# Kernel optimization log

Measured on AMD Instinct MI355X. Metric: run time of the kernel, lower is better.

Reference implementation:

```python
"""Hybrid bidirectional encoder trunk (2 layers), applied with the same weights to two request batches.

Inputs:  x_prompt (BATCH, SEQ, D_MODEL), x_sample (DEC_BATCH, DEC_SEQ, D_MODEL), plus weights.
Outputs: (y_prompt (BATCH, SEQ, D_MODEL), y_sample (DEC_BATCH, DEC_SEQ, D_MODEL)).

Each layer: h += 1/2 SwiGLU(RMSNorm(h)); h += Mixer(RMSNorm(h)); h += 1/2 SwiGLU(RMSNorm(h)).
Even layers: Mixer = [A: dilated sliding-window attention (mixture of dilations, ALiBi) ||
                      B: GQA with per-head RMS-normed q/k and 2-D axial rotary positions],
             one combined input projection, outputs concatenated into one output projection.
Odd layers:  Mixer = C: windowed (+-128) GQA with a learned per-head sink logit and ALiBi.
Final RMSNorm.
"""
import jax, jax.numpy as jnp
from jax import lax
import numpy as np

D_MODEL = 1024
BATCH = 1
SEQ = 16384
DEPTH = 2
DEC_BATCH = 4
DEC_SEQ = 4096

HEAD_DIM = 64
GRID_W = 64
BLOCK = 128
D_FF = 2816
EPS = 1e-6
NEG = -1e30
A_HEADS = 8
A_BRANCHES = ((128, 1), (512, 4), (2048, 16))
B_Q_HEADS = 8
B_KV_HEADS = 2
ROPE_THETA = 10000.0
C_Q_HEADS = 16
C_KV_HEADS = 4
C_WINDOW = 128

N_EVEN = (DEPTH + 1) // 2
N_ODD = DEPTH // 2
A_W = A_HEADS * HEAD_DIM
BQ_W = B_Q_HEADS * HEAD_DIM
BKV_W = B_KV_HEADS * HEAD_DIM
AB_COLS = 3 * A_W + BQ_W + 2 * BKV_W
AB_OUT = A_W + BQ_W
CQ_W = C_Q_HEADS * HEAD_DIM
CKV_W = C_KV_HEADS * HEAD_DIM
C_COLS = CQ_W + 2 * CKV_W


def alibi_slopes(n):
    return jnp.asarray(2.0 ** (-8.0 * (np.arange(n) + 1) / n), dtype=jnp.float32)


def rmsnorm(x, g):
    xf = x.astype(jnp.float32)
    y = xf * lax.rsqrt(jnp.mean(xf * xf, axis=-1, keepdims=True) + EPS)
    return (y * g.astype(jnp.float32)).astype(x.dtype)


def swiglu(x, w1, w3, w2):
    return (jax.nn.silu(x @ w1) * (x @ w3)) @ w2


def dilated_attention(q, k, v, slopes):
    """q,k,v: (B,T,H,Dh). Each branch gathers keys at offsets d*j, |d*j| <= window/2.
    Branch outputs are combined weighted by their softmax denominators."""
    bsz, T, H, Dh = q.shape
    nb = T // BLOCK
    scale = Dh ** -0.5
    offsets = [np.arange(-(w // (2 * d)), w // (2 * d) + 1) * d for (w, d) in A_BRANCHES]
    qb = q.reshape(bsz, nb, BLOCK, H, Dh).swapaxes(0, 1)
    starts = jnp.arange(nb) * BLOCK

    def one_block(args):
        qblk, start = args
        qf = qblk.astype(jnp.float32) * scale
        qpos = start + jnp.arange(BLOCK)
        ms, ls, os_ = [], [], []
        for off in offsets:
            off_j = jnp.asarray(off, dtype=jnp.int32)
            idx = qpos[:, None] + off_j[None, :]
            valid = (idx >= 0) & (idx < T)
            idxc = jnp.clip(idx, 0, T - 1)
            kg = jnp.take(k, idxc, axis=1).astype(jnp.float32)
            vg = jnp.take(v, idxc, axis=1).astype(jnp.float32)
            s = jnp.einsum('bqhd,bqkhd->bhqk', qf, kg)
            s = s - slopes[:, None, None] * jnp.abs(off_j.astype(jnp.float32))[None, None, :]
            s = jnp.where(valid[None, None], s, NEG)
            m = jnp.max(s, axis=-1, keepdims=True)
            p = jnp.exp(s - m)
            l = jnp.sum(p, axis=-1, keepdims=True)
            o = jnp.einsum('bhqk,bqkhd->bhqd', p, vg) / l
            ms.append(m); ls.append(l); os_.append(o)
        m_all = jnp.stack(ms)
        wgt = jnp.exp(m_all - jnp.max(m_all, axis=0, keepdims=True)) * jnp.stack(ls)
        out = jnp.sum(wgt * jnp.stack(os_), axis=0) / jnp.sum(wgt, axis=0)
        return out.transpose(0, 2, 1, 3)

    out = lax.map(one_block, (qb, starts))
    return out.swapaxes(0, 1).reshape(bsz, T, H, Dh)


def axial_rope(T):
    rows = T // GRID_W
    row = jnp.repeat(jnp.arange(rows), GRID_W).astype(jnp.float32)
    col = jnp.tile(jnp.arange(GRID_W), rows).astype(jnp.float32)
    half = HEAD_DIM // 2
    freqs = ROPE_THETA ** (-jnp.arange(0, half, 2, dtype=jnp.float32) / half)
    ang = jnp.concatenate([row[:, None] * freqs, col[:, None] * freqs], axis=-1)
    return jnp.cos(ang)[:, None, :], jnp.sin(ang)[:, None, :]


def apply_rope(x, cos, sin):
    xf = x.astype(jnp.float32)
    x1, x2 = xf[..., 0::2], xf[..., 1::2]
    r = jnp.stack([x1 * cos - x2 * sin, x1 * sin + x2 * cos], axis=-1)
    return r.reshape(xf.shape)


def global_gqa(q, k, v):
    """q: (B,T,Hq,Dh) f32, k,v: (B,T,Hkv,Dh). Dense bidirectional, 128-query blocks."""
    bsz, T, Hq, Dh = q.shape
    Hkv = k.shape[2]
    G = Hq // Hkv
    nb = T // BLOCK
    scale = Dh ** -0.5
    kf = k.astype(jnp.float32)
    vf = v.astype(jnp.float32)
    qb = (q * scale).reshape(bsz, nb, BLOCK, Hkv, G, Dh).swapaxes(0, 1)

    def one_block(qblk):
        s = jnp.einsum('bqhgd,bkhd->bhgqk', qblk, kf)
        p = jax.nn.softmax(s, axis=-1)
        return jnp.einsum('bhgqk,bkhd->bqhgd', p, vf)

    out = lax.map(one_block, qb)
    return out.swapaxes(0, 1).reshape(bsz, T, Hq, Dh)


def banded_sink_gqa(q, k, v, sinks, slopes):
    """q: (B,T,Hq,Dh), k,v: (B,T,Hkv,Dh); |t-s| <= C_WINDOW, ALiBi, per-head sink logit."""
    bsz, T, Hq, Dh = q.shape
    Hkv = k.shape[2]
    G = Hq // Hkv
    nb = T // BLOCK
    scale = Dh ** -0.5
    qb = q.astype(jnp.float32).reshape(bsz, nb, BLOCK, Hkv, G, Dh) * scale

    def band(x):
        xp = jnp.pad(x.astype(jnp.float32), ((0, 0), (BLOCK, BLOCK), (0, 0), (0, 0)))
        xp = xp.reshape(bsz, nb + 2, BLOCK, Hkv, Dh)
        return jnp.concatenate([xp[:, :-2], xp[:, 1:-1], xp[:, 2:]], axis=2)

    kw, vw = band(k), band(v)
    rel = (jnp.arange(3 * BLOCK) - BLOCK)[None, :] - jnp.arange(BLOCK)[:, None]
    kpos = (jnp.arange(nb) * BLOCK)[:, None] + jnp.arange(3 * BLOCK)[None, :] - BLOCK
    valid = (jnp.abs(rel)[None] <= C_WINDOW) & ((kpos >= 0) & (kpos < T))[:, None, :]
    s = jnp.einsum('bnqhgd,bnkhd->bnhgqk', qb, kw)
    s = s - slopes.reshape(Hkv, G)[:, :, None, None] * jnp.abs(rel).astype(jnp.float32)
    s = jnp.where(valid[None, :, None, None], s, NEG)
    sk = sinks.astype(jnp.float32).reshape(Hkv, G)[:, :, None, None]
    m = jnp.maximum(jnp.max(s, axis=-1, keepdims=True), sk)
    p = jnp.exp(s - m)
    denom = jnp.sum(p, axis=-1, keepdims=True) + jnp.exp(sk - m)
    o = jnp.einsum('bnhgqk,bnkhd->bnqhgd', p / denom, vw)
    return o.reshape(bsz, T, Hq, Dh)


def mixer_ab(u, w_in, w_out, q_gain, k_gain):
    bsz, T, _ = u.shape
    proj = u @ w_in
    splits = list(np.cumsum([A_W, A_W, A_W, BQ_W, BKV_W]))
    aq, ak, av, bq, bk, bv = jnp.split(proj, splits, axis=-1)
    shp = lambda t, h: t.reshape(bsz, T, h, HEAD_DIM)
    a_out = dilated_attention(shp(aq, A_HEADS), shp(ak, A_HEADS), shp(av, A_HEADS), alibi_slopes(A_HEADS))
    cos, sin = axial_rope(T)
    bqh = apply_rope(rmsnorm(shp(bq, B_Q_HEADS), q_gain), cos, sin)
    bkh = apply_rope(rmsnorm(shp(bk, B_KV_HEADS), k_gain), cos, sin)
    b_out = global_gqa(bqh, bkh, shp(bv, B_KV_HEADS))
    cat = jnp.concatenate([a_out.reshape(bsz, T, A_W), b_out.reshape(bsz, T, BQ_W)], axis=-1).astype(u.dtype)
    return cat @ w_out


def mixer_c(u, w_in, w_out, sinks):
    bsz, T, _ = u.shape
    proj = u @ w_in
    cq, ck, cv = jnp.split(proj, [CQ_W, CQ_W + CKV_W], axis=-1)
    o = banded_sink_gqa(cq.reshape(bsz, T, C_Q_HEADS, HEAD_DIM), ck.reshape(bsz, T, C_KV_HEADS, HEAD_DIM),
                        cv.reshape(bsz, T, C_KV_HEADS, HEAD_DIM), sinks, alibi_slopes(C_Q_HEADS))
    return o.reshape(bsz, T, CQ_W).astype(u.dtype) @ w_out


def trunk(x, norm_g, ffn_w1, ffn_w3, ffn_w2, ab_w_in, ab_w_out, ab_q_gain, ab_k_gain,
          c_w_in, c_w_out, c_sink, final_g):
    h = x
    for layer in range(DEPTH):
        h = h + 0.5 * swiglu(rmsnorm(h, norm_g[layer, 0]), ffn_w1[layer, 0], ffn_w3[layer, 0], ffn_w2[layer, 0])
        u = rmsnorm(h, norm_g[layer, 1])
        i = layer // 2
        if layer % 2 == 0:
            h = h + mixer_ab(u, ab_w_in[i], ab_w_out[i], ab_q_gain[i], ab_k_gain[i])
        else:
            h = h + mixer_c(u, c_w_in[i], c_w_out[i], c_sink[i])
        h = h + 0.5 * swiglu(rmsnorm(h, norm_g[layer, 2]), ffn_w1[layer, 1], ffn_w3[layer, 1], ffn_w2[layer, 1])
    return rmsnorm(h, final_g)


def setup_inputs(seed: int = 0) -> dict:
    key = jax.random.key(seed)
    ks = jax.random.split(key, 16)
    f32 = jnp.float32
    nrm = lambda k, shape, fan_in: jax.random.normal(k, shape, f32) * (fan_in ** -0.5)
    return {
        "x_prompt": jax.random.normal(ks[0], (BATCH, SEQ, D_MODEL), f32),
        "x_sample": jax.random.normal(ks[1], (DEC_BATCH, DEC_SEQ, D_MODEL), f32),
        "norm_g": 1.0 + 0.01 * jax.random.normal(ks[2], (DEPTH, 3, D_MODEL), f32),
        "ffn_w1": nrm(ks[3], (DEPTH, 2, D_MODEL, D_FF), D_MODEL),
        "ffn_w3": nrm(ks[4], (DEPTH, 2, D_MODEL, D_FF), D_MODEL),
        "ffn_w2": nrm(ks[5], (DEPTH, 2, D_FF, D_MODEL), D_FF),
        "ab_w_in": nrm(ks[6], (N_EVEN, D_MODEL, AB_COLS), D_MODEL),
        "ab_w_out": nrm(ks[7], (N_EVEN, AB_OUT, D_MODEL), AB_OUT),
        "ab_q_gain": 1.0 + 0.01 * jax.random.normal(ks[8], (N_EVEN, HEAD_DIM), f32),
        "ab_k_gain": 1.0 + 0.01 * jax.random.normal(ks[9], (N_EVEN, HEAD_DIM), f32),
        "c_w_in": nrm(ks[10], (N_ODD, D_MODEL, C_COLS), D_MODEL),
        "c_w_out": nrm(ks[11], (N_ODD, CQ_W, D_MODEL), CQ_W),
        "c_sink": jax.random.normal(ks[12], (N_ODD, C_Q_HEADS), f32),
        "final_g": 1.0 + 0.01 * jax.random.normal(ks[13], (D_MODEL,), f32),
    }


def reference(x_prompt, x_sample, norm_g, ffn_w1, ffn_w3, ffn_w2, ab_w_in, ab_w_out, ab_q_gain, ab_k_gain,
              c_w_in, c_w_out, c_sink, final_g):
    y_prompt = trunk(x_prompt, norm_g, ffn_w1, ffn_w3, ffn_w2, ab_w_in, ab_w_out, ab_q_gain, ab_k_gain,
                     c_w_in, c_w_out, c_sink, final_g)
    y_sample = trunk(x_sample, norm_g, ffn_w1, ffn_w3, ffn_w2, ab_w_in, ab_w_out, ab_q_gain, ab_k_gain,
                     c_w_in, c_w_out, c_sink, final_g)
    return (y_prompt, y_sample)
```

## Files before the change

kernel.hip:

```cpp
#include <hip/hip_runtime.h>
#include <hip/hip_cooperative_groups.h>
#include <cstdio>
namespace cg = cooperative_groups;

typedef unsigned short bf16_t;
typedef short bf16x8 __attribute__((ext_vector_type(8)));
typedef float f32x16 __attribute__((ext_vector_type(16)));
#define DI __device__ __forceinline__
#define OPAQUE_TID(v) int v = threadIdx.x; asm volatile("" : "+v"(v))
#define MFMA32(a, b, c) __builtin_amdgcn_mfma_f32_32x32x16_bf16((a), (b), (c), 0, 0, 0)

constexpr int NTOK = 32768, DM = 1024, DFF = 2816;
constexpr int PROMPT_T = 16384, SAMPLE_T = 4096;
constexpr float EPS = 1e-6f;
constexpr float LOG2E = 1.4426950408889634f;

constexpr size_t W_UPA = 0, W_DNA = 5767168, W_UPB = 8650752, W_DNB = 14417920, W_IN = 17301504, W_OUT = 19660800, W_TOTAL = 20709376;

struct Params {
  const float* x_prompt; const float* x_sample; const float* norm_g; const float* w1; const float* w3; const float* w2;
  const float* ab_w_in; const float* ab_w_out; const float* ab_qg; const float* ab_kg;
  const float* c_w_in; const float* c_w_out; const float* c_sink; const float* final_g;
  float* h; bf16_t* wts; bf16_t* xn; bf16_t* big; unsigned* bar; float* ssq; bf16_t* h16;
  int ffn_chunks; int pad;
};

DI bf16_t f2bf(float x) { unsigned u = __float_as_uint(x); u += 0x7fffu + ((u >> 16) & 1u); return (bf16_t)(u >> 16); }
DI float bf2f(bf16_t v) { return __uint_as_float(((unsigned)v) << 16); }
DI float bflo(unsigned u) { return __uint_as_float(u << 16); }
DI float bfhi(unsigned u) { return __uint_as_float(u & 0xffff0000u); }
typedef __bf16 bf16x2_t __attribute__((ext_vector_type(2)));
typedef float f32x2_t __attribute__((ext_vector_type(2)));
DI unsigned pack2(float lo, float hi) { f32x2_t v = {lo, hi}; return __builtin_bit_cast(unsigned, __builtin_convertvector(v, bf16x2_t)); }
DI int crow(int reg, int h) { return (reg & 3) + 8 * (reg >> 2) + 4 * h; }

DI void convert_tile(const float* __restrict__ src, int K, int N, int kt, int nt, bf16_t* __restrict__ dst, int mode, const float* __restrict__ g, float* lds) {
  OPAQUE_TID(tid);
#pragma unroll 4
  for (int i = 0; i < 8; ++i) { int e = tid + 512 * i; int kk = e >> 6, nn = e & 63; lds[kk * 65 + nn] = src[(size_t)(kt * 64 + kk) * N + nt * 64 + nn] * (g ? g[kt * 64 + kk] : 1.f); }
  __syncthreads();
  { const int nn = tid >> 3, kc = tid & 7, n = nt * 64 + nn;
    const int drow = (mode == 0) ? n : ((n >> 7) * 256 + (n & 127) + (mode == 2 ? 128 : 0));
    const float* lp = lds + kc * 8 * 65 + nn;
    uint4 v; v.x = pack2(lp[0], lp[65]); v.y = pack2(lp[130], lp[195]); v.z = pack2(lp[260], lp[325]); v.w = pack2(lp[390], lp[455]);
    *(uint4*)(dst + (size_t)drow * K + kt * 64 + kc * 8) = v; }
  __syncthreads();
}

DI void convert_phase(const Params& p, int layer, float* lds) {
  const int n_in = (layer == 0) ? 2304 : 1536;
  const int t_up = 16 * 44, t_dn = 44 * 16, t_in = 16 * (n_in / 64), t_out = 16 * 16;
  const int total = 4 * t_up + 2 * t_dn + t_in + t_out;
  for (int u = blockIdx.x; u < total; u += gridDim.x) {
    int r = u; const float* src; bf16_t* dst; int K, N, mode; const float* g = nullptr;
    if (r < 6 * t_up) {
      int mtx = r / t_up; r -= mtx * t_up; int f = mtx / 3, which = mtx % 3;
      size_t base = (size_t)(layer * 2 + f) * DM * DFF;
      if (which == 0) { src = p.w1 + base; K = DM; N = DFF; mode = 1; dst = p.wts + (f ? W_UPB : W_UPA); g = p.norm_g + (layer * 3 + (f ? 2 : 0)) * DM; }
      else if (which == 1) { src = p.w3 + base; K = DM; N = DFF; mode = 2; dst = p.wts + (f ? W_UPB : W_UPA); g = p.norm_g + (layer * 3 + (f ? 2 : 0)) * DM; }
      else { src = p.w2 + base; K = DFF; N = DM; mode = 0; dst = p.wts + (f ? W_DNB : W_DNA); }
    } else if (r < 6 * t_up + t_in) {
      r -= 6 * t_up; src = (layer == 0) ? p.ab_w_in : p.c_w_in; K = DM; N = n_in; mode = 0; dst = p.wts + W_IN; g = p.norm_g + (layer * 3 + 1) * DM;
    } else {
      r -= 6 * t_up + t_in; src = (layer == 0) ? p.ab_w_out : p.c_w_out; K = DM; N = DM; mode = 0; dst = p.wts + W_OUT;
    }
    const int ntn = N / 64; const int kt = r / ntn, nt = r % ntn;
    convert_tile(src, K, N, kt, nt, dst, mode, g, lds);
  }
}

DI void init_phase(const Params& p) {
  OPAQUE_TID(tid);
  const int lane = tid & 63, wave = tid >> 6;
  for (int row = blockIdx.x * 8 + wave; row < NTOK; row += gridDim.x * 8) {
    const float* src = (row < PROMPT_T) ? p.x_prompt + (size_t)row * DM : p.x_sample + (size_t)(row - PROMPT_T) * DM;
    float ss = 0.f;
#pragma unroll
    for (int i = 0; i < 4; ++i) { const float4 v = *(const float4*)(src + lane * 4 + 256 * i); ss += v.x * v.x + v.y * v.y + v.z * v.z + v.w * v.w;
      uint2 o2; o2.x = pack2(v.x, v.y); o2.y = pack2(v.z, v.w); *(uint2*)(p.h16 + (size_t)row * DM + lane * 4 + 256 * i) = o2; }
#pragma unroll
    for (int o = 32; o > 0; o >>= 1) ss += __shfl_xor(ss, o);
    if (lane < 16) p.ssq[(size_t)row * 16 + lane] = (lane == 0) ? ss : 0.f;
  }
}
DI void final_norm_phase(const Params& p) {
  OPAQUE_TID(tid);
  const int lane = tid & 63, wave = tid >> 6;
  float4 gv[4];
#pragma unroll
  for (int i = 0; i < 4; ++i) gv[i] = *(const float4*)(p.final_g + lane * 4 + 256 * i);
  for (int row = blockIdx.x * 8 + wave; row < NTOK; row += gridDim.x * 8) {
    float4 v[4]; float ss = 0.f;
#pragma unroll
    for (int i = 0; i < 4; ++i) { const uint2 u = *(const uint2*)(p.xn + (size_t)row * DM + lane * 4 + 256 * i);
      v[i].x = bflo(u.x); v[i].y = bfhi(u.x); v[i].z = bflo(u.y); v[i].w = bfhi(u.y); ss += v[i].x * v[i].x + v[i].y * v[i].y + v[i].z * v[i].z + v[i].w * v[i].w; }
#pragma unroll
    for (int o = 32; o > 0; o >>= 1) ss += __shfl_xor(ss, o);
    const float r = rsqrtf(ss * (1.0f / DM) + EPS);
#pragma unroll
    for (int i = 0; i < 4; ++i) { float4 y; y.x = v[i].x * r * gv[i].x; y.y = v[i].y * r * gv[i].y; y.z = v[i].z * r * gv[i].z; y.w = v[i].w * r * gv[i].w;
      *(float4*)(p.h + (size_t)row * DM + lane * 4 + 256 * i) = y; }
  }
}

typedef float f32x4 __attribute__((ext_vector_type(4)));
typedef unsigned u32x4 __attribute__((ext_vector_type(4)));
#define PG8_LAS __attribute__((address_space(3)))
constexpr int BM = 256, BK = 64, HALF = 128, HTB = HALF * BK * 2, STAGE_B = 4 * HTB, NXCD = 8, WGM = 8;
DI int lds_byte(int r, int c) { const int st = (r >> 4) * 2 + (c >> 5), rr = r & 15, cc = c & 31, ob = rr * 64 + cc * 2; return st * 1024 + (ob ^ (((ob >> 9) & 1) << 5)); }
DI void stage_rc(int b, int& R, int& C) { const int st = b / 1024, sb = b % 1024, swz = sb ^ (((sb >> 9) & 1) << 5); R = (st >> 1) * 16 + swz / 64; C = (st & 1) * 32 + (swz % 64) / 2; }
DI int perm32(int rho) { const int n = rho >> 4, i = rho & 15; return 8 * (i >> 2) + 4 * n + (i & 3); }
struct Unit { int pm, pn; };
struct StaticOrder {
  int nM, nN, nwg, G, c;
  DI void init(int M, int N, int G_, int c_) { nM = M / BM; nN = N / BM; nwg = nM * nN; G = G_; c = c_; }
  DI bool next(int i, Unit& u) const {
    const long L = (long)i * G + c; if (L >= nwg) return false;
    int wgid = (int)L; { const int q = nwg / NXCD, r = nwg % NXCD, xcd = wgid % NXCD, off = wgid / NXCD; wgid = (xcd < r ? xcd * (q + 1) : r * (q + 1) + (xcd - r) * q) + off; }
    const int nig = WGM * nN, gid = wgid / nig, fm = gid * WGM, gsz = (nM - fm) < WGM ? (nM - fm) : WGM;
    u.pm = fm + ((wgid % nig) % gsz); u.pn = (wgid % nig) / gsz; return true;
  }
};
constexpr int RT_OFF = 8 * HTB + 64;
DI void acc_zero(f32x4 (&acc)[2][2][4][2]) {
#pragma unroll
  for (int a = 0; a < 2; ++a)
#pragma unroll
    for (int b = 0; b < 2; ++b)
#pragma unroll
      for (int m = 0; m < 4; ++m)
#pragma unroll
        for (int n = 0; n < 2; ++n) acc[a][b][m][n] = (f32x4){0.f, 0.f, 0.f, 0.f};
}
struct EpiProj {
  static constexpr bool PERM = true, NEEDS_R = true;
  bf16_t* O; int ldc; const float* ssq;
  DI void init(f32x4 (&acc)[2][2][4][2], const Unit&, int, int, int, int) const { acc_zero(acc); }
  DI void operator()(const f32x4 (&acc)[2][2][4][2], const Unit& u, int wr, int wc, int fr, int fq, const PG8_LAS float* rt) const {
    const int row0 = u.pm * BM + wr * 64 + fr, col0 = u.pn * BM + wc * 32 + 8 * fq;
#pragma unroll
    for (int ai = 0; ai < 2; ++ai)
#pragma unroll
      for (int m = 0; m < 4; ++m) { bf16_t* rowp = O + (size_t)(row0 + ai * HALF + m * 16) * ldc + col0; const float r = rt[ai * HALF + wr * 64 + m * 16 + fr];
#pragma unroll
        for (int bj = 0; bj < 2; ++bj) { const f32x4 v0 = acc[ai][bj][m][0] * r, v1 = acc[ai][bj][m][1] * r;
          u32x4 w; w.x = pack2(v0[0], v0[1]); w.y = pack2(v0[2], v0[3]); w.z = pack2(v1[0], v1[1]); w.w = pack2(v1[2], v1[3]);
          *(u32x4*)(rowp + bj * HALF) = w; } }
  }
};
struct EpiUp {
  static constexpr bool PERM = true, NEEDS_R = true;
  bf16_t* O; const float* ssq;
  DI void init(f32x4 (&acc)[2][2][4][2], const Unit&, int, int, int, int) const { acc_zero(acc); }
  DI void operator()(const f32x4 (&acc)[2][2][4][2], const Unit& u, int wr, int wc, int fr, int fq, const PG8_LAS float* rt) const {
    const int row0 = u.pm * BM + wr * 64 + fr, col0 = u.pn * HALF + wc * 32 + 8 * fq;
#pragma unroll
    for (int ai = 0; ai < 2; ++ai)
#pragma unroll
      for (int m = 0; m < 4; ++m) {
        const float r = rt[ai * HALF + wr * 64 + m * 16 + fr];
        float a[8];
#pragma unroll
        for (int n = 0; n < 2; ++n)
#pragma unroll
          for (int j = 0; j < 4; ++j) { const float u1 = acc[ai][0][m][n][j] * r, u3 = acc[ai][1][m][n][j] * r; a[4 * n + j] = u1 * u3 * __builtin_amdgcn_rcpf(1.f + __builtin_amdgcn_exp2f(-LOG2E * u1)); }
        u32x4 w; w.x = pack2(a[0], a[1]); w.y = pack2(a[2], a[3]); w.z = pack2(a[4], a[5]); w.w = pack2(a[6], a[7]);
        *(u32x4*)(O + (size_t)(row0 + ai * HALF + m * 16) * DFF + col0) = w; }
  }
};
struct EpiResid {
  static constexpr bool PERM = true, NEEDS_R = false;
  const bf16_t* src; bf16_t* dst; float coef; float* ssq;
  DI void init(f32x4 (&acc)[2][2][4][2], const Unit& u, int wr, int wc, int fr, int fq) const {
    const int row0 = u.pm * BM + wr * 64 + fr, col0 = u.pn * BM + wc * 32 + 8 * fq; const float ic = 1.f / coef;
#pragma unroll
    for (int ai = 0; ai < 2; ++ai)
#pragma unroll
      for (int m = 0; m < 4; ++m) { const bf16_t* rowp = src + (size_t)(row0 + ai * HALF + m * 16) * DM + col0;
#pragma unroll
        for (int bj = 0; bj < 2; ++bj) { const u32x4 w = *(const u32x4*)(rowp + bj * HALF);
          acc[ai][bj][m][0] = (f32x4){bflo(w.x), bfhi(w.x), bflo(w.y), bfhi(w.y)} * ic; acc[ai][bj][m][1] = (f32x4){bflo(w.z), bfhi(w.z), bflo(w.w), bfhi(w.w)} * ic; } }
  }
  DI void operator()(const f32x4 (&acc)[2][2][4][2], const Unit& u, int wr, int wc, int fr, int fq, const PG8_LAS float*) const {
    const int row0 = u.pm * BM + wr * 64 + fr, col0 = u.pn * BM + wc * 32 + 8 * fq;
#pragma unroll
    for (int ai = 0; ai < 2; ++ai)
#pragma unroll
      for (int m = 0; m < 4; ++m) { const int row = row0 + ai * HALF + m * 16; bf16_t* rowp = dst + (size_t)row * DM + col0; float ss = 0.f;
#pragma unroll
        for (int bj = 0; bj < 2; ++bj) { const f32x4 v0 = acc[ai][bj][m][0] * coef, v1 = acc[ai][bj][m][1] * coef;
          ss += v0[0] * v0[0] + v0[1] * v0[1] + v0[2] * v0[2] + v0[3] * v0[3] + v1[0] * v1[0] + v1[1] * v1[1] + v1[2] * v1[2] + v1[3] * v1[3];
          u32x4 w; w.x = pack2(v0[0], v0[1]); w.y = pack2(v0[2], v0[3]); w.z = pack2(v1[0], v1[1]); w.w = pack2(v1[2], v1[3]);
          *(u32x4*)(rowp + bj * HALF) = w; }
        ss += __shfl_xor(ss, 16); ss += __shfl_xor(ss, 32);
        if (fq == 0) ssq[(size_t)row * 16 + u.pn * 4 + wc] = ss; }
  }
};

template <class Epi>
DI void gemm_phase(const bf16_t* __restrict__ gA, const bf16_t* __restrict__ gBt, int M, int N, int K, const Epi& E, char* lds_generic) {
  PG8_LAS unsigned char* lds = (PG8_LAS unsigned char*)lds_generic;
  OPAQUE_TID(tid);
  const int wid = __builtin_amdgcn_readfirstlane(tid >> 6), lane = tid & 63, wr = wid >> 2, wc = wid & 3, fr = lane & 15, fq = lane >> 4;
  const int nt = K / BK;
  StaticOrder S; S.init(M, N, gridDim.x, blockIdx.x);
  unsigned voffA[2], voffB[2];
#pragma unroll
  for (int i = 0; i < 2; ++i) { int R, C; stage_rc(tid * 16 + i * 8192, R, C); const int Rb = Epi::PERM ? ((R & ~31) + perm32(R & 31)) : R;
    voffA[i] = (unsigned)(R * K + C) * 2u; voffB[i] = (unsigned)(Rb * K + C) * 2u; }
  const size_t kstep = (size_t)(BK * 2);
  const size_t hstep = (size_t)HALF * K * 2;
  const size_t tstep = 2 * hstep;
  const unsigned ldsw = (unsigned)wid * 1024u;
  const int aoff = lds_byte(wr * 64 + fr, fq * 8), boff = lds_byte(wc * 32 + fr, fq * 8);
#define PG8_SA(b, h) (((b) * 2 + (h)) * HTB)
#define PG8_SB(b, h) ((4 + (b) * 2 + (h)) * HTB)
#define PG8_STAGE(bufoff, gbase, voff) do { _Pragma("unroll") for (int _i = 0; _i < 2; ++_i) \
    __builtin_amdgcn_global_load_lds((const unsigned*)((const char*)(gbase) + (voff)[_i]), (PG8_LAS unsigned*)(lds + (bufoff) + ldsw + _i * 8192), 16, 0, 0); } while (0)
#define PG8_LDA(dst, b, h) do { _Pragma("unroll") for (int m = 0; m < 4; ++m) _Pragma("unroll") for (int k = 0; k < 2; ++k) dst[m][k] = *(const PG8_LAS bf16x8*)(lds + PG8_SA(b, h) + aoff + m * 2048 + k * 1024); } while (0)
#define PG8_LDB(dst, b, h) do { _Pragma("unroll") for (int n = 0; n < 2; ++n) _Pragma("unroll") for (int k = 0; k < 2; ++k) dst[n][k] = *(const PG8_LAS bf16x8*)(lds + PG8_SB(b, h) + boff + n * 2048 + k * 1024); } while (0)
#define PG8_MMA(ai, bj, At, Bt) do { __builtin_amdgcn_s_setprio(1); _Pragma("unroll") for (int m = 0; m < 4; ++m) _Pragma("unroll") for (int n = 0; n < 2; ++n) _Pragma("unroll") for (int k = 0; k < 2; ++k) \
    acc[ai][bj][m][n] = __builtin_amdgcn_mfma_f32_16x16x32_bf16(Bt[n][k], At[m][k], acc[ai][bj][m][n], 0, 0, 0); __builtin_amdgcn_s_setprio(0); } while (0)
#define PG8_WAIT_V(n) asm volatile("s_waitcnt vmcnt(" #n ")" ::: "memory")
#define PG8_WAIT_L(n) asm volatile("s_waitcnt lgkmcnt(" #n ")" ::: "memory")
#define PG8_BAR __builtin_amdgcn_s_barrier()
#define PG8_SCHED __builtin_amdgcn_sched_barrier(0)
  Unit cur, nxt; int ui = 0;
  if (!S.next(0, cur)) return;
  f32x4 acc[2][2][4][2];
  E.init(acc, cur, wr, wc, fr, fq);
#define PG8_RTAB(unit, buf) do { if constexpr (Epi::NEEDS_R) { const int rr_ = tid >> 1, hf_ = tid & 1; \
    const float4* sp_ = (const float4*)(E.ssq + (size_t)((unit).pm * BM + rr_) * 16 + hf_ * 8); const float4 a_ = sp_[0], b_ = sp_[1]; \
    float ss_ = a_.x + a_.y + a_.z + a_.w + b_.x + b_.y + b_.z + b_.w; ss_ += __shfl_xor(ss_, 1); \
    if (!hf_) ((PG8_LAS float*)(lds + RT_OFF))[(buf) * 256 + rr_] = rsqrtf(ss_ * (1.0f / DM) + EPS); } } while (0)
  PG8_RTAB(cur, 0);
  bf16x8 At[4][2], B0[2][2], B1[2][2];
  const char* cA = (const char*)gA + (size_t)cur.pm * tstep; const char* cB = (const char*)gBt + (size_t)cur.pn * tstep;
  PG8_STAGE(PG8_SB(0, 0), cB, voffB); PG8_STAGE(PG8_SA(0, 0), cA, voffA); PG8_STAGE(PG8_SB(0, 1), cB + hstep, voffB); PG8_STAGE(PG8_SA(0, 1), cA + hstep, voffA);
  if (wr == 1) PG8_BAR;
  PG8_WAIT_V(4); PG8_BAR;
  PG8_STAGE(PG8_SB(1, 0), cB + kstep, voffB); PG8_STAGE(PG8_SA(1, 0), cA + kstep, voffA); PG8_STAGE(PG8_SB(1, 1), cB + hstep + kstep, voffB);
  PG8_WAIT_V(6); PG8_BAR;
  for (;;) {
    const bool has_next = S.next(ui + 1, nxt);
    const char* nA = has_next ? (const char*)gA + (size_t)nxt.pm * tstep : cA; const char* nB = has_next ? (const char*)gBt + (size_t)nxt.pn * tstep : cB;
    for (int t = 0; t < nt; t += 2) {
      const bool last = (t == nt - 2);
      const char* a1 = cA + (size_t)(t + 1) * kstep;
      const char* a2 = last ? nA : cA + (size_t)(t + 2) * kstep; const char* b2 = last ? nB : cB + (size_t)(t + 2) * kstep;
      const char* a3 = a2 + kstep; const char* b3 = b2 + kstep;
      PG8_LDB(B0, 0, 0); PG8_SCHED; PG8_LDA(At, 0, 0); PG8_STAGE(PG8_SA(1, 1), a1 + hstep, voffA);
      PG8_WAIT_L(8); PG8_BAR; PG8_WAIT_L(0); PG8_MMA(0, 0, At, B0); PG8_BAR; PG8_SCHED;
      PG8_LDB(B1, 0, 1); PG8_STAGE(PG8_SB(0, 0), b2, voffB);
      PG8_BAR; PG8_WAIT_L(0); PG8_MMA(0, 1, At, B1); PG8_BAR;
      PG8_LDA(At, 0, 1); PG8_STAGE(PG8_SA(0, 0), a2, voffA);
      PG8_BAR; PG8_WAIT_L(0); PG8_MMA(1, 0, At, B0); PG8_BAR; PG8_SCHED;
      PG8_STAGE(PG8_SB(0, 1), b2 + hstep, voffB);
      PG8_WAIT_V(6); PG8_BAR; PG8_MMA(1, 1, At, B1); PG8_BAR;
      PG8_LDB(B0, 1, 0); PG8_SCHED; PG8_LDA(At, 1, 0); PG8_STAGE(PG8_SA(0, 1), a2 + hstep, voffA);
      PG8_WAIT_L(8); PG8_BAR; PG8_WAIT_L(0); PG8_MMA(0, 0, At, B0); PG8_BAR; PG8_SCHED;
      PG8_LDB(B1, 1, 1); PG8_STAGE(PG8_SB(1, 0), b3, voffB);
      PG8_BAR; PG8_WAIT_L(0); PG8_MMA(0, 1, At, B1); PG8_BAR;
      PG8_LDA(At, 1, 1); PG8_STAGE(PG8_SA(1, 0), a3, voffA);
      PG8_BAR; PG8_WAIT_L(0); PG8_MMA(1, 0, At, B0); PG8_BAR; PG8_SCHED;
      PG8_STAGE(PG8_SB(1, 1), b3 + hstep, voffB);
      PG8_WAIT_V(6); PG8_BAR; PG8_MMA(1, 1, At, B1); PG8_BAR;
    }
    E(acc, cur, wr, wc, fr, fq, (const PG8_LAS float*)(lds + RT_OFF) + (ui & 1) * 256);
    if (!has_next) break;
    E.init(acc, nxt, wr, wc, fr, fq);
    PG8_RTAB(nxt, (ui + 1) & 1);
    cur = nxt; cA = nA; cB = nB; ++ui;
  }
  PG8_WAIT_V(0);
  if (wr == 0) PG8_BAR;
  PG8_BAR;
#undef PG8_RTAB
#undef PG8_SA
#undef PG8_SB
#undef PG8_STAGE
#undef PG8_LDA
#undef PG8_LDB
#undef PG8_MMA
#undef PG8_WAIT_V
#undef PG8_WAIT_L
#undef PG8_BAR
#undef PG8_SCHED
}

DI void bprep_phase(const Params& p) {
  OPAQUE_TID(tid);
  const int pi = tid & 31, tl = tid >> 5;
  const float fr = exp2f(-(float)((pi & 15) * 2) * (1.0f / 32.0f) * 13.287712379549449f);
  const float qg0 = p.ab_qg[2 * pi], qg1 = p.ab_qg[2 * pi + 1], kg0 = p.ab_kg[2 * pi], kg1 = p.ab_kg[2 * pi + 1];
  for (int t = blockIdx.x * 16 + tl; t < NTOK; t += gridDim.x * 16) {
    const int pos = (t < PROMPT_T) ? t : ((t - PROMPT_T) & (SAMPLE_T - 1));
    const float ang = (float)((pi < 16) ? (pos >> 6) : (pos & 63)) * fr;
    const float cs = __cosf(ang), sn = __sinf(ang);
    unsigned* rowp = (unsigned*)(p.big + (size_t)t * 2304);
#pragma unroll
    for (int hd = 0; hd < 10; ++hd) {
      const int col = (hd < 8) ? (1536 + hd * 64) : (2048 + (hd - 8) * 64);
      unsigned u = rowp[(col >> 1) + pi];
      float x1 = bflo(u), x2 = bfhi(u);
      float ss = x1 * x1 + x2 * x2;
#pragma unroll
      for (int o = 16; o > 0; o >>= 1) ss += __shfl_xor(ss, o);
      const float r = rsqrtf(ss * (1.0f / 64.0f) + EPS);
      x1 = x1 * r * ((hd < 8) ? qg0 : kg0); x2 = x2 * r * ((hd < 8) ? qg1 : kg1);
      rowp[(col >> 1) + pi] = pack2(x1 * cs - x2 * sn, x1 * sn + x2 * cs);
    }
  }
}

template <int MODE>
DI void naive_attn(const Params& p, const bf16_t* __restrict__ proj, int ld, int qoff, int koff, int voff, int nqh, int G, bf16_t* cat, int cat_off) {
  const int total = NTOK * nqh;
  for (int idx = blockIdx.x * 256 + threadIdx.x; idx < total; idx += gridDim.x * 256) {
    const int head = idx / NTOK, t = idx % NTOK, hk = head / G;
    const int seq_base = (t < PROMPT_T) ? 0 : (PROMPT_T + ((t - PROMPT_T) / SAMPLE_T) * SAMPLE_T);
    const int T = (t < PROMPT_T) ? PROMPT_T : SAMPLE_T;
    const int pos = t - seq_base;
    float q[64], o[64];
    { const uint4* qp = (const uint4*)(proj + (size_t)t * ld + qoff + head * 64);
#pragma unroll
      for (int c = 0; c < 8; ++c) { uint4 v = qp[c]; q[8*c] = bflo(v.x); q[8*c+1] = bfhi(v.x); q[8*c+2] = bflo(v.y); q[8*c+3] = bfhi(v.y); q[8*c+4] = bflo(v.z); q[8*c+5] = bfhi(v.z); q[8*c+6] = bflo(v.w); q[8*c+7] = bfhi(v.w); } }
#pragma unroll
    for (int d = 0; d < 64; ++d) o[d] = 0.f;
    float m = -1e30f, l = 0.f, slope = 0.f;
    if (MODE == 0) slope = exp2f(-(float)(head + 1));
    if (MODE == 2) { slope = exp2f(-0.5f * (float)(head + 1)); m = p.c_sink[head]; l = 1.f; }
    const int nkeys = (MODE == 0) ? 387 : (MODE == 1 ? T : 257);
    for (int j = 0; j < nkeys; ++j) {
      int off;
      if (MODE == 0) { const int br = j / 129, jj = j % 129 - 64; off = jj * (br == 0 ? 1 : (br == 1 ? 4 : 16)); }
      else if (MODE == 1) off = j - pos;
      else off = j - 128;
      const int kp = pos + off;
      if (kp < 0 || kp >= T) continue;
      const uint4* kptr = (const uint4*)(proj + (size_t)(seq_base + kp) * ld + koff + hk * 64);
      float s = 0.f;
#pragma unroll
      for (int c = 0; c < 8; ++c) { uint4 v = kptr[c];
        s += q[8*c] * bflo(v.x) + q[8*c+1] * bfhi(v.x) + q[8*c+2] * bflo(v.y) + q[8*c+3] * bfhi(v.y) + q[8*c+4] * bflo(v.z) + q[8*c+5] * bfhi(v.z) + q[8*c+6] * bflo(v.w) + q[8*c+7] * bfhi(v.w); }
      s *= 0.125f;
      if (MODE != 1) s -= slope * fabsf((float)off);
      const float mn = fmaxf(m, s); const float al = __expf(m - mn), pw = __expf(s - mn);
      m = mn; l = l * al + pw;
      const uint4* vptr = (const uint4*)(proj + (size_t)(seq_base + kp) * ld + voff + hk * 64);
#pragma unroll
      for (int c = 0; c < 8; ++c) { uint4 v = vptr[c];
        o[8*c] = o[8*c] * al + pw * bflo(v.x); o[8*c+1] = o[8*c+1] * al + pw * bfhi(v.x); o[8*c+2] = o[8*c+2] * al + pw * bflo(v.y); o[8*c+3] = o[8*c+3] * al + pw * bfhi(v.y);
        o[8*c+4] = o[8*c+4] * al + pw * bflo(v.z); o[8*c+5] = o[8*c+5] * al + pw * bfhi(v.z); o[8*c+6] = o[8*c+6] * al + pw * bflo(v.w); o[8*c+7] = o[8*c+7] * al + pw * bfhi(v.w); }
    }
    const float inv = 1.f / l;
    uint4* op = (uint4*)(cat + (size_t)t * DM + cat_off + head * 64);
#pragma unroll
    for (int c = 0; c < 8; ++c) { uint4 v; v.x = pack2(o[8*c] * inv, o[8*c+1] * inv); v.y = pack2(o[8*c+2] * inv, o[8*c+3] * inv); v.z = pack2(o[8*c+4] * inv, o[8*c+5] * inv); v.w = pack2(o[8*c+6] * inv, o[8*c+7] * inv); op[c] = v; }
  }
}

typedef short s16x4 __attribute__((ext_vector_type(4)));
typedef __attribute__((address_space(3))) s16x4* lds_s16x4_ptr;
DI s16x4 vtr(const char* p) { return __builtin_amdgcn_ds_read_tr16_b64_v4i16((lds_s16x4_ptr)p); }

template <int MODE, int NQ, int TS>
DI void attn_unit(const bf16_t* __restrict__ proj, int ld, int seq_base, int kt0, int kt1, int koff, int voff,
                  int q0w, int qoff, int ooff, float slope2, float sink2, bf16_t* __restrict__ cat, char* lds, float* part_o, float* part_ml) {
  OPAQUE_TID(tid);
  const int lane = tid & 63, wave = tid >> 6, r32 = lane & 31, hh = lane >> 5;
  constexpr float C2 = 0.125f * LOG2E;
  constexpr int NS = 6;
  bf16x8 qf[NQ][4];
#pragma unroll
  for (int nq = 0; nq < NQ; ++nq) { const bf16_t* qp = proj + (size_t)(seq_base + TS * (q0w + 32 * nq + r32)) * ld + qoff + hh * 8;
#pragma unroll
    for (int ks = 0; ks < 4; ++ks) qf[nq][ks] = *(const bf16x8*)(qp + ks * 16); }
  f32x16 o[NQ][2];
  float m2[NQ], l[NQ];
#pragma unroll
  for (int nq = 0; nq < NQ; ++nq) {
    if (MODE == 0) {
      const size_t tok = (size_t)(seq_base + q0w + 32 * nq + r32);
      const float* po = part_o + tok * 512 + ooff + 4 * hh; const float* pm = part_ml + (tok * 8 + (ooff >> 6)) * 2;
      m2[nq] = pm[0]; l[nq] = hh ? 0.f : pm[1];
#pragma unroll
      for (int g = 0; g < 4; ++g) { const float4 a = *(const float4*)(po + 8 * g), b = *(const float4*)(po + 32 + 8 * g);
        o[nq][0][4 * g] = a.x; o[nq][0][4 * g + 1] = a.y; o[nq][0][4 * g + 2] = a.z; o[nq][0][4 * g + 3] = a.w;
        o[nq][1][4 * g] = b.x; o[nq][1][4 * g + 1] = b.y; o[nq][1][4 * g + 2] = b.z; o[nq][1][4 * g + 3] = b.w; }
    } else {
      m2[nq] = (MODE == 2) ? sink2 : -1e30f; l[nq] = 0.f;
#pragma unroll
      for (int r = 0; r < 16; ++r) { o[nq][0][r] = 0.f; o[nq][1][r] = 0.f; }
    }
  }
  PG8_LAS unsigned char* L = (PG8_LAS unsigned char*)lds;
  const int kkey_ = wave * 8 + (lane >> 3);
  const bf16_t* kg = proj + (size_t)(seq_base + TS * kkey_) * ld + koff + (((lane & 7) ^ ((kkey_ >> 1) & 7)) * 8);
  const bf16_t* vg = proj + (size_t)(seq_base + TS * ((wave & 3) * 16 + (lane >> 2))) * ld + voff + ((wave >> 2) * 4 + (lane & 3)) * 8;
  const unsigned sdst = (unsigned)__builtin_amdgcn_readfirstlane(wave * 1024);
#define ATT_ISSUE(tile, slot) do { const size_t go_ = (size_t)(tile) * 64 * TS * ld; \
    __builtin_amdgcn_global_load_lds((const unsigned*)(kg + go_), (PG8_LAS unsigned*)(L + (slot) * 16384 + sdst), 16, 0, 0); \
    __builtin_amdgcn_global_load_lds((const unsigned*)(vg + go_), (PG8_LAS unsigned*)(L + (slot) * 16384 + 8192 + sdst), 16, 0, 0); } while (0)
  const int ktl = kt1 - 1;
  constexpr int TAB_OFF = 6 * 16384, TAB_N = (MODE == 3) ? 640 : 1024, TAB_ZERO = TAB_N / 2;
  if (MODE == 0 || MODE == 3) {
    float* tab = (float*)(lds + TAB_OFF);
    for (int e = tid; e < TAB_N; e += 512) {
      const int oo = e - TAB_ZERO, aa = oo < 0 ? -oo : oo;
      if (MODE == 0) {
        const int c = (aa <= 64 ? 1 : 0) + (((oo & 3) == 0 && aa <= 256) ? 1 : 0) + (((oo & 15) == 0 && aa <= 256) ? 1 : 0);
        tab[e] = c ? (-slope2 * (float)aa + (c == 1 ? 0.f : (c == 2 ? 1.f : 1.5849625007f))) : -1e30f;
      } else {
        tab[e] = (aa >= 17 && aa <= 64) ? -slope2 * (float)(16 * aa) : -1e30f;
      }
    }
  }
  if (MODE == 2) {
    float* tab = (float*)(lds + TAB_OFF) + (wave & 3) * 384;
#pragma unroll
    for (int i = 0; i < 3; ++i) { const int e = (wave >> 2) * 64 + lane + 128 * i; const int oo = e - 192, aa = oo < 0 ? -oo : oo; tab[e] = (aa <= 128) ? -slope2 * (float)aa : -1e30f; }
  }
  ATT_ISSUE(kt0, 0); ATT_ISSUE((kt0 + 1 < ktl ? kt0 + 1 : ktl), 1); ATT_ISSUE((kt0 + 2 < ktl ? kt0 + 2 : ktl), 2); ATT_ISSUE((kt0 + 3 < ktl ? kt0 + 3 : ktl), 3);
  asm volatile("s_waitcnt vmcnt(6) lgkmcnt(0)\n\ts_barrier" ::: "memory");
  int kfo4[4];
#pragma unroll
  for (int ks = 0; ks < 4; ++ks) kfo4[ks] = r32 * 128 + (((2 * ks + hh) ^ ((r32 >> 1) & 7)) << 4);
  const int vfo = 8192 + (4 * hh + ((lane & 15) >> 2)) * 64 + ((lane >> 4) & 1) * 32 + (lane & 3) * 8;
  const bool g2 = wave >= 4;
  f32x16 s[NQ][2];
  bf16x8 pf[NQ][4];
  constexpr int WIN = (MODE == 0) ? 256 : 64;
  auto tile_active = [&](int kt) -> bool { return (MODE != 0 && MODE != 3) || ((kt * 64 + 63 >= q0w - WIN) && (kt * 64 <= q0w + 32 * NQ - 1 + WIN)); };
  auto QK = [&](int slot) {
    const char* kb_ = lds + slot * 16384;
#pragma unroll
    for (int nq = 0; nq < NQ; ++nq)
#pragma unroll
      for (int r = 0; r < 16; ++r) { s[nq][0][r] = 0.f; s[nq][1][r] = 0.f; }
#pragma unroll
    for (int ks = 0; ks < 4; ++ks) {
      const bf16x8 k0 = *(const bf16x8*)(kb_ + kfo4[ks]), k1 = *(const bf16x8*)(kb_ + kfo4[ks] + 4096);
#pragma unroll
      for (int nq = 0; nq < NQ; ++nq) { s[nq][0] = MFMA32(k0, qf[nq][ks], s[nq][0]); s[nq][1] = MFMA32(k1, qf[nq][ks], s[nq][1]); }
    }
  };
  auto SM = [&](int kt) {
#pragma unroll
    for (int nq = 0; nq < NQ; ++nq) {
      f32x16& s0 = s[nq][0]; f32x16& s1 = s[nq][1];
      float mx = -1e30f;
      if (MODE == 1) {
      } else if (MODE == 0 || MODE == 3) {
        const float* tb = (const float*)(lds + TAB_OFF) + (kt * 64 + 4 * hh - (q0w + 32 * nq + r32) + TAB_ZERO);
#pragma unroll
        for (int r = 0; r < 16; ++r) {
          const float va = fmaf(s0[r], C2, tb[(r & 3) + 8 * (r >> 2)]), vb = fmaf(s1[r], C2, tb[(r & 3) + 8 * (r >> 2) + 32]);
          s0[r] = va; s1[r] = vb; mx = fmaxf(mx, fmaxf(va, vb));
        }
      } else {
        const float* tb = (const float*)(lds + TAB_OFF) + (wave & 3) * 384 + (kt * 64 + 4 * hh - (q0w + 32 * nq + r32) + 192);
#pragma unroll
        for (int r = 0; r < 16; ++r) {
          const float va = fmaf(s0[r], C2, tb[(r & 3) + 8 * (r >> 2)]), vb = fmaf(s1[r], C2, tb[(r & 3) + 8 * (r >> 2) + 32]);
          s0[r] = va; s1[r] = vb; mx = fmaxf(mx, fmaxf(va, vb));
        }
      }
      float mn;
      if (MODE == 1) {
        mn = sink2;
      } else {
        if (__any(mx > m2[nq] + 8.f)) {
          mx = fmaxf(mx, __shfl_xor(mx, 32));
          mn = fmaxf(m2[nq], mx);
          const float alpha = __builtin_amdgcn_exp2f(m2[nq] - mn);
          l[nq] *= alpha;
#pragma unroll
          for (int r = 0; r < 16; ++r) { o[nq][0][r] *= alpha; o[nq][1][r] *= alpha; }
          m2[nq] = mn;
        }
        mn = m2[nq];
      }
      float ls = 0.f;
#pragma unroll
      for (int r = 0; r < 16; ++r) {
        float pa, pb;
        if (MODE == 1) { pa = __builtin_amdgcn_exp2f(fmaf(s0[r], C2, -mn)); pb = __builtin_amdgcn_exp2f(fmaf(s1[r], C2, -mn)); }
        else { pa = __builtin_amdgcn_exp2f(s0[r] - mn); pb = __builtin_amdgcn_exp2f(s1[r] - mn); }
        s0[r] = pa; s1[r] = pb; ls += pa + pb;
      }
      l[nq] += ls;
#pragma unroll
      for (int ks = 0; ks < 4; ++ks) {
        uint4 t4;
        const int rb = 8 * (ks & 1);
        if (ks < 2) { t4.x = pack2(s0[rb], s0[rb + 1]); t4.y = pack2(s0[rb + 2], s0[rb + 3]); t4.z = pack2(s0[rb + 4], s0[rb + 5]); t4.w = pack2(s0[rb + 6], s0[rb + 7]); }
        else { t4.x = pack2(s1[rb], s1[rb + 1]); t4.y = pack2(s1[rb + 2], s1[rb + 3]); t4.z = pack2(s1[rb + 4], s1[rb + 5]); t4.w = pack2(s1[rb + 6], s1[rb + 7]); }
        pf[nq][ks] = __builtin_bit_cast(bf16x8, t4);
      }
    }
  };
  auto PV = [&](int slot) {
    const char* vb_ = lds + slot * 16384 + vfo;
#pragma unroll
    for (int ks = 0; ks < 4; ++ks) {
      const s16x4 a0 = vtr(vb_ + ks * 1024), a1 = vtr(vb_ + ks * 1024 + 512);
      const s16x4 b0 = vtr(vb_ + 4096 + ks * 1024), b1 = vtr(vb_ + 4096 + ks * 1024 + 512);
      const bf16x8 v0 = __builtin_shufflevector(a0, a1, 0, 1, 2, 3, 4, 5, 6, 7);
      const bf16x8 v1 = __builtin_shufflevector(b0, b1, 0, 1, 2, 3, 4, 5, 6, 7);
#pragma unroll
      for (int nq = 0; nq < NQ; ++nq) { o[nq][0] = MFMA32(v0, pf[nq][ks], o[nq][0]); o[nq][1] = MFMA32(v1, pf[nq][ks], o[nq][1]); }
    }
  };
  int slot = 0, sp = 0;
  for (int kt = kt0; kt < kt1; ++kt) {
    { const int tn = (kt + 4 < ktl) ? kt + 4 : ktl; int s4 = slot + 4; if (s4 >= NS) s4 -= NS; ATT_ISSUE(tn, s4); }
    const bool act = tile_active(kt);
    if (!g2) {
      if (act) { QK(slot); SM(kt); PV(slot); }
    } else {
      if (kt > kt0 && tile_active(kt - 1)) PV(sp);
      if (act) { QK(slot); SM(kt); }
    }
    asm volatile("s_waitcnt vmcnt(6) lgkmcnt(0)\n\ts_barrier" ::: "memory");
    sp = slot; slot = (slot + 1 == NS) ? 0 : slot + 1;
  }
  if (g2 && tile_active(ktl)) PV(sp);
  asm volatile("s_waitcnt vmcnt(0)\n\ts_barrier" ::: "memory");
#undef ATT_ISSUE
  if (MODE == 3) {
#pragma unroll
    for (int nq = 0; nq < NQ; ++nq) {
      const float lt = l[nq] + __shfl_xor(l[nq], 32);
      const size_t tok = (size_t)(seq_base + TS * (q0w + 32 * nq + r32));
      float* po = part_o + tok * 512 + ooff + 4 * hh; float* pm = part_ml + (tok * 8 + (ooff >> 6)) * 2;
      if (hh == 0) { pm[0] = m2[nq]; pm[1] = lt; }
#pragma unroll
      for (int g = 0; g < 4; ++g) {
        *(float4*)(po + 8 * g) = make_float4(o[nq][0][4 * g], o[nq][0][4 * g + 1], o[nq][0][4 * g + 2], o[nq][0][4 * g + 3]);
        *(float4*)(po + 32 + 8 * g) = make_float4(o[nq][1][4 * g], o[nq][1][4 * g + 1], o[nq][1][4 * g + 2], o[nq][1][4 * g + 3]);
      }
    }
    return;
  }
#pragma unroll
  for (int nq = 0; nq < NQ; ++nq) {
    float lt = l[nq] + __shfl_xor(l[nq], 32);
    if (MODE == 2) lt += __builtin_amdgcn_exp2f(sink2 - m2[nq]);
    const float inv = 1.f / lt;
    bf16_t* op = cat + (size_t)(seq_base + q0w + 32 * nq + r32) * DM + ooff + 4 * hh;
#pragma unroll
    for (int g = 0; g < 4; ++g) {
      uint2 a, b;
      a.x = pack2(o[nq][0][4 * g] * inv, o[nq][0][4 * g + 1] * inv); a.y = pack2(o[nq][0][4 * g + 2] * inv, o[nq][0][4 * g + 3] * inv);
      b.x = pack2(o[nq][1][4 * g] * inv, o[nq][1][4 * g + 1] * inv); b.y = pack2(o[nq][1][4 * g + 2] * inv, o[nq][1][4 * g + 3] * inv);
      *(uint2*)(op + 8 * g) = a; *(uint2*)(op + 32 + 8 * g) = b;
    }
  }
}

DI void attn_far_phase(const Params& p, char* lds) {
  OPAQUE_TID(tid0);
  const int wave = tid0 >> 6;
  float* part_o = p.h + (size_t)NTOK * 512;
  float* part_ml = (float*)(p.big + (size_t)NTOK * 2304);
  for (int u = blockIdx.x; u < 1024; u += gridDim.x) {
    const int head = u >> 7, v = u & 127;
    int seq_base, T16, rho, n0;
    if (v < 64) { seq_base = 0; T16 = PROMPT_T / 16; rho = v >> 2; n0 = (v & 3) * 256; }
    else { const int w = v - 64; seq_base = PROMPT_T + (w >> 4) * SAMPLE_T; T16 = SAMPLE_T / 16; rho = w & 15; n0 = 0; }
    int kt0 = (n0 - 64) >> 6; if (kt0 < 0) kt0 = 0;
    int kt1 = ((n0 + 255 + 64) >> 6) + 1; if (kt1 > (T16 >> 6)) kt1 = T16 >> 6;
    attn_unit<3, 1, 16>(p.big, 2304, seq_base + rho, kt0, kt1, 512 + head * 64, 1024 + head * 64, n0 + wave * 32, head * 64, head * 64,
                        exp2f(-(float)(head + 1)) * LOG2E, 0.f, p.xn, lds, part_o, part_ml);
  }
}

DI void attn_phase_l0(const Params& p, char* lds) {
  OPAQUE_TID(tid0);
  const int wave = tid0 >> 6;
  float* part_o = p.h + (size_t)NTOK * 512;
  float* part_ml = (float*)(p.big + (size_t)NTOK * 2304);
  float mref;
  { float gq = fabsf(p.ab_qg[tid0 & 63]), gk = fabsf(p.ab_kg[tid0 & 63]);
#pragma unroll
    for (int o = 32; o > 0; o >>= 1) { gq = fmaxf(gq, __shfl_xor(gq, o)); gk = fmaxf(gk, __shfl_xor(gk, o)); }
    mref = 8.f * gq * gk * LOG2E; }
  for (int u = blockIdx.x; u < 1536; u += gridDim.x) {
    if (u < 512) {
      int seq_base, T, kvh, qt;
      if (u < 256) { seq_base = 0; T = PROMPT_T; kvh = u >> 7; qt = u & 127; }
      else { const int v = u - 256; seq_base = PROMPT_T + (v >> 6) * SAMPLE_T; T = SAMPLE_T; kvh = (v >> 5) & 1; qt = v & 31; }
      const int head = kvh * 4 + (wave & 3);
      attn_unit<1, 2, 1>(p.big, 2304, seq_base, 0, T >> 6, 2048 + kvh * 64, 2176 + kvh * 64, qt * 128 + (wave >> 2) * 64, 1536 + head * 64, 512 + head * 64, 0.f, mref, p.xn, lds, nullptr, nullptr);
    } else {
      const int v = u - 512, head = v >> 7, tok0 = (v & 127) * 256;
      const int seq_base = (tok0 < PROMPT_T) ? 0 : (PROMPT_T + ((tok0 - PROMPT_T) / SAMPLE_T) * SAMPLE_T);
      const int T = (tok0 < PROMPT_T) ? PROMPT_T : SAMPLE_T;
      const int q0b = tok0 - seq_base;
      int kt0 = (q0b - 256) >> 6; if (kt0 < 0) kt0 = 0;
      int kt1 = ((q0b + 255 + 256) >> 6) + 1; if (kt1 > (T >> 6)) kt1 = T >> 6;
      attn_unit<0, 1, 1>(p.big, 2304, seq_base, kt0, kt1, 512 + head * 64, 1024 + head * 64, q0b + wave * 32, head * 64, head * 64,
                         exp2f(-(float)(head + 1)) * LOG2E, 0.f, p.xn, lds, part_o, part_ml);
    }
  }
}

DI void attn_phase_l1(const Params& p, char* lds) {
  OPAQUE_TID(tid0);
  const int wave = tid0 >> 6;
  for (int u = blockIdx.x; u < 2048; u += gridDim.x) {
    const int kvh = u >> 9, tok0 = (u & 511) * 64;
    const int seq_base = (tok0 < PROMPT_T) ? 0 : (PROMPT_T + ((tok0 - PROMPT_T) / SAMPLE_T) * SAMPLE_T);
    const int T = (tok0 < PROMPT_T) ? PROMPT_T : SAMPLE_T;
    const int q0 = tok0 - seq_base, head = kvh * 4 + (wave & 3);
    int kt0 = (q0 - 128) >> 6; if (kt0 < 0) kt0 = 0;
    int kt1 = ((q0 + 63 + 128) >> 6) + 1; if (kt1 > (T >> 6)) kt1 = T >> 6;
    attn_unit<2, 1, 1>(p.big, 1536, seq_base, kt0, kt1, 1024 + kvh * 64, 1280 + kvh * 64, q0 + (wave >> 2) * 32, head * 64, head * 64,
                       exp2f(-0.5f * (float)(head + 1)) * LOG2E, p.c_sink[head] * LOG2E, p.xn, lds, nullptr, nullptr);
  }
}

#define XB_TMO      128
#define XB_XCNT(j)  (256  + 64 * (j))
#define XB_XSUB(j)  (1280 + 64 * (j))
#define XB_XGEN(j)  (2304 + 64 * (j))
#define XB_TOP      3328
#define XB_TOPGEN   3392
#define XCD_BAR_WORDS 3456
#define XB_SPIN_CAP (1u << 22)
DI unsigned xb_ld(unsigned* p) { return __hip_atomic_load(p, __ATOMIC_RELAXED, __HIP_MEMORY_SCOPE_AGENT); }
DI unsigned xb_add(unsigned* p, unsigned v) { return __hip_atomic_fetch_add(p, v, __ATOMIC_RELAXED, __HIP_MEMORY_SCOPE_AGENT); }
DI unsigned xb_xcc_id() { return (unsigned)__builtin_amdgcn_s_getreg((3 << 11) | 20) & 0xFu; }
#define XB_SPIN(cond, bar) do { unsigned _sp = 0; while (cond) { __builtin_amdgcn_s_sleep(1); \
    if ((++_sp & 255u) == 0u) { if (xb_ld(&(bar)[XB_TMO])) break; if (_sp > XB_SPIN_CAP) { atomicAdd(&(bar)[XB_TMO], 1u); break; } } } } while (0)
struct XcdBarrier { unsigned* bar; unsigned x; volatile unsigned* st; };
DI void xcd_barrier_complete(unsigned* bar, unsigned x, unsigned& nloc, unsigned& nx) {
  const unsigned G = gridDim.x;
  unsigned sum, cnt, mine, sp = 0u;
  for (;;) {
    sum = 0u; cnt = 0u; mine = 0u;
#pragma unroll
    for (unsigned j = 0; j < 16; ++j) { const unsigned c = xb_ld(&bar[XB_XCNT(j)]); sum += c; cnt += (c > 0u) ? 1u : 0u; mine = (j == x) ? c : mine; }
    if (sum == G) break;
    __builtin_amdgcn_s_sleep(1);
    if ((++sp & 255u) == 0u) { if (xb_ld(&bar[XB_TMO])) break; if (sp > XB_SPIN_CAP) { atomicAdd(&bar[XB_TMO], 1u); break; } }
  }
  nloc = mine > 0u ? mine : 1u; nx = cnt > 0u ? cnt : 1u;
}
DI void xcd_barrier(const XcdBarrier& b) {
  asm volatile("s_waitcnt vmcnt(0)" ::: "memory");
  __syncthreads();
  if (threadIdx.x == 0) {
    unsigned* bar = b.bar;
    __builtin_amdgcn_s_waitcnt(0);
    unsigned nloc = b.st[0], nx = b.st[1];
    if (nloc == 0u) { xcd_barrier_complete(bar, b.x, nloc, nx); b.st[0] = nloc; b.st[1] = nx; }
    const unsigned old = xb_add(&bar[XB_XSUB(b.x)], 1u);
    const unsigned gen = old / nloc;
    if (old + 1u == (gen + 1u) * nloc) {
      __builtin_amdgcn_fence(__ATOMIC_RELEASE, "agent");
      asm volatile("s_waitcnt vmcnt(0)" ::: "memory");
      const unsigned og = xb_add(&bar[XB_TOP], 1u);
      const unsigned tg = og / nx;
      if (og + 1u == (tg + 1u) * nx) xb_add(&bar[XB_TOPGEN], 1u);
      else XB_SPIN(xb_ld(&bar[XB_TOPGEN]) == tg, bar);
      __builtin_amdgcn_fence(__ATOMIC_ACQUIRE, "agent");
      xb_add(&bar[XB_XGEN(b.x)], 1u);
      asm volatile("s_waitcnt vmcnt(0)" ::: "memory");
    } else {
      XB_SPIN(xb_ld(&bar[XB_XGEN(b.x)]) == gen, bar);
      __builtin_amdgcn_fence(__ATOMIC_ACQUIRE, "agent");
      asm volatile("s_waitcnt vmcnt(0)" ::: "memory");
    }
  }
  __syncthreads();
}

__global__ void __launch_bounds__(512) fwd_megakernel(Params p) {
  cg::grid_group grid = cg::this_grid();
  __shared__ __attribute__((aligned(1024))) char lds[8 * HTB + 64 + 2048];
  volatile unsigned* bst = (volatile unsigned*)(lds + 8 * HTB);
  if (threadIdx.x < 2) bst[threadIdx.x] = 0u;
  __syncthreads();
  XcdBarrier xb; xb.bar = p.bar; xb.x = xb_xcc_id(); xb.st = bst;
  if (threadIdx.x == 0) (void)xb_add(&p.bar[XB_XCNT(xb.x)], 1u);
  convert_phase(p, 0, (float*)lds);
  init_phase(p);
  grid.sync();
  for (int layer = 0; layer < 2; ++layer) {
    for (int f = 0; f < 2; ++f) {
      if (f == 1) {
        if (layer == 0) gemm_phase(p.h16, p.wts + W_IN, NTOK, 2304, DM, EpiProj{p.big, 2304, p.ssq}, lds);
        else gemm_phase(p.h16, p.wts + W_IN, NTOK, 1536, DM, EpiProj{p.big, 1536, p.ssq}, lds);
        xcd_barrier(xb);
        if (layer == 0) {
          bprep_phase(p);
          attn_far_phase(p, lds);
          xcd_barrier(xb);
          attn_phase_l0(p, lds);
        } else {
          attn_phase_l1(p, lds);
        }
        xcd_barrier(xb);
        gemm_phase(p.xn, p.wts + W_OUT, NTOK, DM, DM, EpiResid{p.h16, p.h16, 1.0f, p.ssq}, lds);
        xcd_barrier(xb);
      }
      const int rows = NTOK / p.ffn_chunks;
      const bool last = (layer == 1 && f == 1);
      for (int c = 0; c < p.ffn_chunks; ++c) {
        const size_t ro = (size_t)c * rows;
        gemm_phase(p.h16 + ro * DM, p.wts + (f ? W_UPB : W_UPA), rows, 2 * DFF, DM, EpiUp{p.big, p.ssq + ro * 16}, lds);
        xcd_barrier(xb);
        gemm_phase(p.big, p.wts + (f ? W_DNB : W_DNA), rows, DM, DFF, EpiResid{p.h16 + ro * DM, (last ? p.xn : p.h16) + ro * DM, 0.5f, p.ssq + ro * 16}, lds);
        xcd_barrier(xb);
      }
    }
    if (layer == 0) { convert_phase(p, 1, (float*)lds); xcd_barrier(xb); }
  }
  final_norm_phase(p);
}

extern "C" void kernel_launch(void* const* d_in, const int* in_sizes, int n_in, void* d_out, int out_size, void* d_ws, size_t ws_size, hipStream_t stream) {
  static int grid_blocks = 0;
  if (!grid_blocks) {
    int dev = 0, cus = 0, per_cu = 0;
    hipGetDevice(&dev);
    hipDeviceGetAttribute(&cus, hipDeviceAttributeMultiprocessorCount, dev);
    hipOccupancyMaxActiveBlocksPerMultiprocessor(&per_cu, fwd_megakernel, 512, 0);
    if (per_cu > 1) per_cu = 1;
    if (per_cu < 1) per_cu = 1;
    grid_blocks = cus * per_cu;
  }
  Params p{};
  p.x_prompt = (const float*)d_in[0]; p.x_sample = (const float*)d_in[1]; p.norm_g = (const float*)d_in[2];
  p.w1 = (const float*)d_in[3]; p.w3 = (const float*)d_in[4]; p.w2 = (const float*)d_in[5];
  p.ab_w_in = (const float*)d_in[6]; p.ab_w_out = (const float*)d_in[7]; p.ab_qg = (const float*)d_in[8]; p.ab_kg = (const float*)d_in[9];
  p.c_w_in = (const float*)d_in[10]; p.c_w_out = (const float*)d_in[11]; p.c_sink = (const float*)d_in[12]; p.final_g = (const float*)d_in[13];
  p.h = (float*)d_out;
  char* ws = (char*)d_ws;
  const size_t MiB = 1024 * 1024;
  p.wts = (bf16_t*)ws;
  p.xn = (bf16_t*)(ws + 40 * MiB);
  p.big = (bf16_t*)(ws + 104 * MiB);
  p.ffn_chunks = (ws_size >= 283 * MiB) ? 1 : 2;
  { const size_t tail = (p.ffn_chunks == 1 ? 280 : 250) * MiB; p.bar = (unsigned*)(ws + tail); p.ssq = (float*)(ws + tail + 65536); }
  p.h16 = (bf16_t*)d_out;
  hipMemsetAsync(p.bar, 0, XCD_BAR_WORDS * sizeof(unsigned), stream);
  p.pad = 0;
  void* args[] = {&p};
  hipError_t e = hipLaunchCooperativeKernel((void*)fwd_megakernel, dim3(grid_blocks), dim3(512), args, 0, stream);
  if (e != hipSuccess) fprintf(stderr, "cooperative launch failed: %s (grid %d)\n", hipGetErrorString(e), grid_blocks);
}
```

Before: 3.798 ms.

## Store norm partials and attention partials in bf16, retile conversion and attention work

Several unrelated changes are bundled. Per-row sum-of-squares partials and the far-attention partial outputs are now stored as bf16 instead of fp32, which halves that traffic. Weight conversion tiles widen from 64 to 256 columns. The rsqrt-table load is prefetched before the epilogue, and the SwiGLU epilogue folds the row scale into fewer multiplies. Q is pre-scaled in bprep so that a fast path can skip the max subtraction when a bound holds. Attention work units are remapped for XCD locality, and layer-1 attention moves to 128-token units with two query subtiles. The first grid.sync is replaced with the XCD barrier. The risks are reduced precision in the ssq and partial-output paths, and possible overflow in the no-max fast path if the mref bound is wrong.

```diff
diff --git a/kernel.hip b/kernel.hip
--- a/kernel.hip
+++ b/kernel.hip
@@ -21,7 +21,7 @@
   const float* x_prompt; const float* x_sample; const float* norm_g; const float* w1; const float* w3; const float* w2;
   const float* ab_w_in; const float* ab_w_out; const float* ab_qg; const float* ab_kg;
   const float* c_w_in; const float* c_w_out; const float* c_sink; const float* final_g;
-  float* h; bf16_t* wts; bf16_t* xn; bf16_t* big; unsigned* bar; float* ssq; bf16_t* h16;
+  float* h; bf16_t* wts; bf16_t* xn; bf16_t* big; unsigned* bar; bf16_t* ssq; bf16_t* h16;
   int ffn_chunks; int pad;
 };
 
@@ -36,21 +36,24 @@
 
 DI void convert_tile(const float* __restrict__ src, int K, int N, int kt, int nt, bf16_t* __restrict__ dst, int mode, const float* __restrict__ g, float* lds) {
   OPAQUE_TID(tid);
-#pragma unroll 4
-  for (int i = 0; i < 8; ++i) { int e = tid + 512 * i; int kk = e >> 6, nn = e & 63; lds[kk * 65 + nn] = src[(size_t)(kt * 64 + kk) * N + nt * 64 + nn] * (g ? g[kt * 64 + kk] : 1.f); }
+#pragma unroll 8
+  for (int i = 0; i < 32; ++i) { const int e = tid + 512 * i, kk = e >> 8, nn = e & 255; lds[kk * 257 + nn] = src[(size_t)(kt * 64 + kk) * N + nt * 256 + nn] * (g ? g[kt * 64 + kk] : 1.f); }
   __syncthreads();
-  { const int nn = tid >> 3, kc = tid & 7, n = nt * 64 + nn;
+#pragma unroll
+  for (int j = 0; j < 4; ++j) {
+    const int pc = tid + 512 * j, nn = pc >> 3, kc = pc & 7, n = nt * 256 + nn;
     const int drow = (mode == 0) ? n : ((n >> 7) * 256 + (n & 127) + (mode == 2 ? 128 : 0));
-    const float* lp = lds + kc * 8 * 65 + nn;
-    uint4 v; v.x = pack2(lp[0], lp[65]); v.y = pack2(lp[130], lp[195]); v.z = pack2(lp[260], lp[325]); v.w = pack2(lp[390], lp[455]);
-    *(uint4*)(dst + (size_t)drow * K + kt * 64 + kc * 8) = v; }
+    const float* lp = lds + kc * 8 * 257 + nn;
+    uint4 v; v.x = pack2(lp[0], lp[257]); v.y = pack2(lp[514], lp[771]); v.z = pack2(lp[1028], lp[1285]); v.w = pack2(lp[1542], lp[1799]);
+    *(uint4*)(dst + (size_t)drow * K + kt * 64 + kc * 8) = v;
+  }
   __syncthreads();
 }
 
 DI void convert_phase(const Params& p, int layer, float* lds) {
   const int n_in = (layer == 0) ? 2304 : 1536;
-  const int t_up = 16 * 44, t_dn = 44 * 16, t_in = 16 * (n_in / 64), t_out = 16 * 16;
-  const int total = 4 * t_up + 2 * t_dn + t_in + t_out;
+  const int t_up = 16 * 11, t_in = 16 * (n_in / 256), t_out = 16 * 4;
+  const int total = 6 * t_up + t_in + t_out;
   for (int u = blockIdx.x; u < total; u += gridDim.x) {
     int r = u; const float* src; bf16_t* dst; int K, N, mode; const float* g = nullptr;
     if (r < 6 * t_up) {
@@ -64,7 +67,7 @@
     } else {
       r -= 6 * t_up + t_in; src = (layer == 0) ? p.ab_w_out : p.c_w_out; K = DM; N = DM; mode = 0; dst = p.wts + W_OUT;
     }
-    const int ntn = N / 64; const int kt = r / ntn, nt = r % ntn;
+    const int ntn = N / 256; const int kt = r / ntn, nt = r % ntn;
     convert_tile(src, K, N, kt, nt, dst, mode, g, lds);
   }
 }
@@ -80,7 +83,7 @@
       uint2 o2; o2.x = pack2(v.x, v.y); o2.y = pack2(v.z, v.w); *(uint2*)(p.h16 + (size_t)row * DM + lane * 4 + 256 * i) = o2; }
 #pragma unroll
     for (int o = 32; o > 0; o >>= 1) ss += __shfl_xor(ss, o);
-    if (lane < 16) p.ssq[(size_t)row * 16 + lane] = (lane == 0) ? ss : 0.f;
+    if (lane < 16) p.ssq[(size_t)row * 16 + lane] = (lane == 0) ? f2bf(ss) : (bf16_t)0;
   }
 }
 DI void final_norm_phase(const Params& p) {
@@ -134,7 +137,7 @@
 }
 struct EpiProj {
   static constexpr bool PERM = true, NEEDS_R = true;
-  bf16_t* O; int ldc; const float* ssq;
+  bf16_t* O; int ldc; const bf16_t* ssq;
   DI void init(f32x4 (&acc)[2][2][4][2], const Unit&, int, int, int, int) const { acc_zero(acc); }
   DI void operator()(const f32x4 (&acc)[2][2][4][2], const Unit& u, int wr, int wc, int fr, int fq, const PG8_LAS float* rt) const {
     const int row0 = u.pm * BM + wr * 64 + fr, col0 = u.pn * BM + wc * 32 + 8 * fq;
@@ -150,7 +153,7 @@
 };
 struct EpiUp {
   static constexpr bool PERM = true, NEEDS_R = true;
-  bf16_t* O; const float* ssq;
+  bf16_t* O; const bf16_t* ssq;
   DI void init(f32x4 (&acc)[2][2][4][2], const Unit&, int, int, int, int) const { acc_zero(acc); }
   DI void operator()(const f32x4 (&acc)[2][2][4][2], const Unit& u, int wr, int wc, int fr, int fq, const PG8_LAS float* rt) const {
     const int row0 = u.pm * BM + wr * 64 + fr, col0 = u.pn * HALF + wc * 32 + 8 * fq;
@@ -158,19 +161,19 @@
     for (int ai = 0; ai < 2; ++ai)
 #pragma unroll
       for (int m = 0; m < 4; ++m) {
-        const float r = rt[ai * HALF + wr * 64 + m * 16 + fr];
+        const float r = rt[ai * HALF + wr * 64 + m * 16 + fr], nr = -LOG2E * r, r2 = r * r;
         float a[8];
 #pragma unroll
         for (int n = 0; n < 2; ++n)
 #pragma unroll
-          for (int j = 0; j < 4; ++j) { const float u1 = acc[ai][0][m][n][j] * r, u3 = acc[ai][1][m][n][j] * r; a[4 * n + j] = u1 * u3 * __builtin_amdgcn_rcpf(1.f + __builtin_amdgcn_exp2f(-LOG2E * u1)); }
+          for (int j = 0; j < 4; ++j) { const float u1 = acc[ai][0][m][n][j], u3 = acc[ai][1][m][n][j]; a[4 * n + j] = (u1 * u3) * (r2 * __builtin_amdgcn_rcpf(1.f + __builtin_amdgcn_exp2f(u1 * nr))); }
         u32x4 w; w.x = pack2(a[0], a[1]); w.y = pack2(a[2], a[3]); w.z = pack2(a[4], a[5]); w.w = pack2(a[6], a[7]);
         *(u32x4*)(O + (size_t)(row0 + ai * HALF + m * 16) * DFF + col0) = w; }
   }
 };
 struct EpiResid {
   static constexpr bool PERM = true, NEEDS_R = false;
-  const bf16_t* src; bf16_t* dst; float coef; float* ssq;
+  const bf16_t* src; bf16_t* dst; float coef; bf16_t* ssq;
   DI void init(f32x4 (&acc)[2][2][4][2], const Unit& u, int wr, int wc, int fr, int fq) const {
     const int row0 = u.pm * BM + wr * 64 + fr, col0 = u.pn * BM + wc * 32 + 8 * fq; const float ic = 1.f / coef;
 #pragma unroll
@@ -193,7 +196,7 @@
           u32x4 w; w.x = pack2(v0[0], v0[1]); w.y = pack2(v0[2], v0[3]); w.z = pack2(v1[0], v1[1]); w.w = pack2(v1[2], v1[3]);
           *(u32x4*)(rowp + bj * HALF) = w; }
         ss += __shfl_xor(ss, 16); ss += __shfl_xor(ss, 32);
-        if (fq == 0) ssq[(size_t)row * 16 + u.pn * 4 + wc] = ss; }
+        if (fq == 0) ssq[(size_t)row * 16 + u.pn * 4 + wc] = f2bf(ss); }
   }
 };
 
@@ -229,11 +232,10 @@
   if (!S.next(0, cur)) return;
   f32x4 acc[2][2][4][2];
   E.init(acc, cur, wr, wc, fr, fq);
-#define PG8_RTAB(unit, buf) do { if constexpr (Epi::NEEDS_R) { const int rr_ = tid >> 1, hf_ = tid & 1; \
-    const float4* sp_ = (const float4*)(E.ssq + (size_t)((unit).pm * BM + rr_) * 16 + hf_ * 8); const float4 a_ = sp_[0], b_ = sp_[1]; \
-    float ss_ = a_.x + a_.y + a_.z + a_.w + b_.x + b_.y + b_.z + b_.w; ss_ += __shfl_xor(ss_, 1); \
-    if (!hf_) ((PG8_LAS float*)(lds + RT_OFF))[(buf) * 256 + rr_] = rsqrtf(ss_ * (1.0f / DM) + EPS); } } while (0)
-  PG8_RTAB(cur, 0);
+#define PG8_RTAB_LOAD(var, unit) do { if constexpr (Epi::NEEDS_R) { var = *(const uint4*)(E.ssq + (size_t)((unit).pm * BM + (tid >> 1)) * 16 + (tid & 1) * 8); } } while (0)
+#define PG8_RTAB_FIN(var, buf) do { if constexpr (Epi::NEEDS_R) { float ss_ = bflo(var.x) + bfhi(var.x) + bflo(var.y) + bfhi(var.y) + bflo(var.z) + bfhi(var.z) + bflo(var.w) + bfhi(var.w); ss_ += __shfl_xor(ss_, 1); \
+    if (!(tid & 1)) ((PG8_LAS float*)(lds + RT_OFF))[(buf) * 256 + (tid >> 1)] = rsqrtf(ss_ * (1.0f / DM) + EPS); } } while (0)
+  { uint4 rt0_ = {0u, 0u, 0u, 0u}; PG8_RTAB_LOAD(rt0_, cur); PG8_RTAB_FIN(rt0_, 0); }
   bf16x8 At[4][2], B0[2][2], B1[2][2];
   const char* cA = (const char*)gA + (size_t)cur.pm * tstep; const char* cB = (const char*)gBt + (size_t)cur.pn * tstep;
   PG8_STAGE(PG8_SB(0, 0), cB, voffB); PG8_STAGE(PG8_SA(0, 0), cA, voffA); PG8_STAGE(PG8_SB(0, 1), cB + hstep, voffB); PG8_STAGE(PG8_SA(0, 1), cA + hstep, voffA);
@@ -266,16 +268,19 @@
       PG8_STAGE(PG8_SB(1, 1), b3 + hstep, voffB);
       PG8_WAIT_V(6); PG8_BAR; PG8_MMA(1, 1, At, B1); PG8_BAR;
     }
+    uint4 rtn_ = {0u, 0u, 0u, 0u};
+    if (has_next) PG8_RTAB_LOAD(rtn_, nxt);
     E(acc, cur, wr, wc, fr, fq, (const PG8_LAS float*)(lds + RT_OFF) + (ui & 1) * 256);
     if (!has_next) break;
+    PG8_RTAB_FIN(rtn_, (ui + 1) & 1);
     E.init(acc, nxt, wr, wc, fr, fq);
-    PG8_RTAB(nxt, (ui + 1) & 1);
     cur = nxt; cA = nA; cB = nB; ++ui;
   }
   PG8_WAIT_V(0);
   if (wr == 0) PG8_BAR;
   PG8_BAR;
-#undef PG8_RTAB
+#undef PG8_RTAB_LOAD
+#undef PG8_RTAB_FIN
 #undef PG8_SA
 #undef PG8_SB
 #undef PG8_STAGE
@@ -308,7 +313,8 @@
       for (int o = 16; o > 0; o >>= 1) ss += __shfl_xor(ss, o);
       const float r = rsqrtf(ss * (1.0f / 64.0f) + EPS);
       x1 = x1 * r * ((hd < 8) ? qg0 : kg0); x2 = x2 * r * ((hd < 8) ? qg1 : kg1);
-      rowp[(col >> 1) + pi] = pack2(x1 * cs - x2 * sn, x1 * sn + x2 * cs);
+      const float qs = (hd < 8) ? 0.125f * LOG2E : 1.f;
+      rowp[(col >> 1) + pi] = pack2((x1 * cs - x2 * sn) * qs, (x1 * sn + x2 * cs) * qs);
     }
   }
 }
@@ -364,9 +370,9 @@
 typedef __attribute__((address_space(3))) s16x4* lds_s16x4_ptr;
 DI s16x4 vtr(const char* p) { return __builtin_amdgcn_ds_read_tr16_b64_v4i16((lds_s16x4_ptr)p); }
 
-template <int MODE, int NQ, int TS>
+template <int MODE, int NQ, int TS, bool FAST = false>
 DI void attn_unit(const bf16_t* __restrict__ proj, int ld, int seq_base, int kt0, int kt1, int koff, int voff,
-                  int q0w, int qoff, int ooff, float slope2, float sink2, bf16_t* __restrict__ cat, char* lds, float* part_o, float* part_ml) {
+                  int q0w, int qoff, int ooff, float slope2, float sink2, bf16_t* __restrict__ cat, char* lds, bf16_t* part_o, float* part_ml) {
   OPAQUE_TID(tid);
   const int lane = tid & 63, wave = tid >> 6, r32 = lane & 31, hh = lane >> 5;
   constexpr float C2 = 0.125f * LOG2E;
@@ -382,12 +388,12 @@
   for (int nq = 0; nq < NQ; ++nq) {
     if (MODE == 0) {
       const size_t tok = (size_t)(seq_base + q0w + 32 * nq + r32);
-      const float* po = part_o + tok * 512 + ooff + 4 * hh; const float* pm = part_ml + (tok * 8 + (ooff >> 6)) * 2;
+      const bf16_t* po = part_o + tok * 512 + ooff + 4 * hh; const float* pm = part_ml + (tok * 8 + (ooff >> 6)) * 2;
       m2[nq] = pm[0]; l[nq] = hh ? 0.f : pm[1];
 #pragma unroll
-      for (int g = 0; g < 4; ++g) { const float4 a = *(const float4*)(po + 8 * g), b = *(const float4*)(po + 32 + 8 * g);
-        o[nq][0][4 * g] = a.x; o[nq][0][4 * g + 1] = a.y; o[nq][0][4 * g + 2] = a.z; o[nq][0][4 * g + 3] = a.w;
-        o[nq][1][4 * g] = b.x; o[nq][1][4 * g + 1] = b.y; o[nq][1][4 * g + 2] = b.z; o[nq][1][4 * g + 3] = b.w; }
+      for (int g = 0; g < 4; ++g) { const uint2 a = *(const uint2*)(po + 8 * g), b = *(const uint2*)(po + 32 + 8 * g);
+        o[nq][0][4 * g] = bflo(a.x); o[nq][0][4 * g + 1] = bfhi(a.x); o[nq][0][4 * g + 2] = bflo(a.y); o[nq][0][4 * g + 3] = bfhi(a.y);
+        o[nq][1][4 * g] = bflo(b.x); o[nq][1][4 * g + 1] = bfhi(b.x); o[nq][1][4 * g + 2] = bflo(b.y); o[nq][1][4 * g + 3] = bfhi(b.y); }
     } else {
       m2[nq] = (MODE == 2) ? sink2 : -1e30f; l[nq] = 0.f;
 #pragma unroll
@@ -417,9 +423,9 @@
     }
   }
   if (MODE == 2) {
-    float* tab = (float*)(lds + TAB_OFF) + (wave & 3) * 384;
-#pragma unroll
-    for (int i = 0; i < 3; ++i) { const int e = (wave >> 2) * 64 + lane + 128 * i; const int oo = e - 192, aa = oo < 0 ? -oo : oo; tab[e] = (aa <= 128) ? -slope2 * (float)aa : -1e30f; }
+    float* tab = (float*)(lds + TAB_OFF) + (wave & 3) * 512;
+#pragma unroll
+    for (int i = 0; i < 4; ++i) { const int e = (wave >> 2) * 64 + lane + 128 * i; const int oo = e - 256, aa = oo < 0 ? -oo : oo; tab[e] = (aa <= 128) ? -slope2 * (float)aa : -1e30f; }
   }
   ATT_ISSUE(kt0, 0); ATT_ISSUE((kt0 + 1 < ktl ? kt0 + 1 : ktl), 1); ATT_ISSUE((kt0 + 2 < ktl ? kt0 + 2 : ktl), 2); ATT_ISSUE((kt0 + 3 < ktl ? kt0 + 3 : ktl), 3);
   asm volatile("s_waitcnt vmcnt(6) lgkmcnt(0)\n\ts_barrier" ::: "memory");
@@ -459,7 +465,7 @@
           s0[r] = va; s1[r] = vb; mx = fmaxf(mx, fmaxf(va, vb));
         }
       } else {
-        const float* tb = (const float*)(lds + TAB_OFF) + (wave & 3) * 384 + (kt * 64 + 4 * hh - (q0w + 32 * nq + r32) + 192);
+        const float* tb = (const float*)(lds + TAB_OFF) + (wave & 3) * 512 + (kt * 64 + 4 * hh - (q0w + 32 * nq + r32) + 256);
 #pragma unroll
         for (int r = 0; r < 16; ++r) {
           const float va = fmaf(s0[r], C2, tb[(r & 3) + 8 * (r >> 2)]), vb = fmaf(s1[r], C2, tb[(r & 3) + 8 * (r >> 2) + 32]);
@@ -485,7 +491,10 @@
 #pragma unroll
       for (int r = 0; r < 16; ++r) {
         float pa, pb;
-        if (MODE == 1) { pa = __builtin_amdgcn_exp2f(fmaf(s0[r], C2, -mn)); pb = __builtin_amdgcn_exp2f(fmaf(s1[r], C2, -mn)); }
+        if (MODE == 1) {
+          if (FAST) { pa = __builtin_amdgcn_exp2f(s0[r]); pb = __builtin_amdgcn_exp2f(s1[r]); }
+          else { pa = __builtin_amdgcn_exp2f(s0[r] - mn); pb = __builtin_amdgcn_exp2f(s1[r] - mn); }
+        }
         else { pa = __builtin_amdgcn_exp2f(s0[r] - mn); pb = __builtin_amdgcn_exp2f(s1[r] - mn); }
         s0[r] = pa; s1[r] = pb; ls += pa + pb;
       }
@@ -533,12 +542,14 @@
     for (int nq = 0; nq < NQ; ++nq) {
       const float lt = l[nq] + __shfl_xor(l[nq], 32);
       const size_t tok = (size_t)(seq_base + TS * (q0w + 32 * nq + r32));
-      float* po = part_o + tok * 512 + ooff + 4 * hh; float* pm = part_ml + (tok * 8 + (ooff >> 6)) * 2;
+      bf16_t* po = part_o + tok * 512 + ooff + 4 * hh; float* pm = part_ml + (tok * 8 + (ooff >> 6)) * 2;
       if (hh == 0) { pm[0] = m2[nq]; pm[1] = lt; }
 #pragma unroll
       for (int g = 0; g < 4; ++g) {
-        *(float4*)(po + 8 * g) = make_float4(o[nq][0][4 * g], o[nq][0][4 * g + 1], o[nq][0][4 * g + 2], o[nq][0][4 * g + 3]);
-        *(float4*)(po + 32 + 8 * g) = make_float4(o[nq][1][4 * g], o[nq][1][4 * g + 1], o[nq][1][4 * g + 2], o[nq][1][4 * g + 3]);
+        uint2 a, b;
+        a.x = pack2(o[nq][0][4 * g], o[nq][0][4 * g + 1]); a.y = pack2(o[nq][0][4 * g + 2], o[nq][0][4 * g + 3]);
+        b.x = pack2(o[nq][1][4 * g], o[nq][1][4 * g + 1]); b.y = pack2(o[nq][1][4 * g + 2], o[nq][1][4 * g + 3]);
+        *(uint2*)(po + 8 * g) = a; *(uint2*)(po + 32 + 8 * g) = b;
       }
     }
     return;
@@ -562,10 +573,10 @@
 DI void attn_far_phase(const Params& p, char* lds) {
   OPAQUE_TID(tid0);
   const int wave = tid0 >> 6;
-  float* part_o = p.h + (size_t)NTOK * 512;
+  bf16_t* part_o = (bf16_t*)(p.h + (size_t)NTOK * 512);
   float* part_ml = (float*)(p.big + (size_t)NTOK * 2304);
   for (int u = blockIdx.x; u < 1024; u += gridDim.x) {
-    const int head = u >> 7, v = u & 127;
+    const int head = u >> 7, v = (u & 127) ^ (((u >> 8) & 1) << 6);
     int seq_base, T16, rho, n0;
     if (v < 64) { seq_base = 0; T16 = PROMPT_T / 16; rho = v >> 2; n0 = (v & 3) * 256; }
     else { const int w = v - 64; seq_base = PROMPT_T + (w >> 4) * SAMPLE_T; T16 = SAMPLE_T / 16; rho = w & 15; n0 = 0; }
@@ -579,7 +590,7 @@
 DI void attn_phase_l0(const Params& p, char* lds) {
   OPAQUE_TID(tid0);
   const int wave = tid0 >> 6;
-  float* part_o = p.h + (size_t)NTOK * 512;
+  bf16_t* part_o = (bf16_t*)(p.h + (size_t)NTOK * 512);
   float* part_ml = (float*)(p.big + (size_t)NTOK * 2304);
   float mref;
   { float gq = fabsf(p.ab_qg[tid0 & 63]), gk = fabsf(p.ab_kg[tid0 & 63]);
@@ -589,12 +600,15 @@
   for (int u = blockIdx.x; u < 1536; u += gridDim.x) {
     if (u < 512) {
       int seq_base, T, kvh, qt;
-      if (u < 256) { seq_base = 0; T = PROMPT_T; kvh = u >> 7; qt = u & 127; }
-      else { const int v = u - 256; seq_base = PROMPT_T + (v >> 6) * SAMPLE_T; T = SAMPLE_T; kvh = (v >> 5) & 1; qt = v & 31; }
+      const int ub = u & 255, xc = ub & 7, xi = ub >> 3;
+      if (u < 256) { seq_base = 0; T = PROMPT_T; kvh = xc >> 2; qt = (xc & 3) * 32 + xi; }
+      else { seq_base = PROMPT_T + (xc >> 1) * SAMPLE_T; T = SAMPLE_T; kvh = xc & 1; qt = xi; }
       const int head = kvh * 4 + (wave & 3);
-      attn_unit<1, 2, 1>(p.big, 2304, seq_base, 0, T >> 6, 2048 + kvh * 64, 2176 + kvh * 64, qt * 128 + (wave >> 2) * 64, 1536 + head * 64, 512 + head * 64, 0.f, mref, p.xn, lds, nullptr, nullptr);
+      if (mref < 40.f) attn_unit<1, 2, 1, true>(p.big, 2304, seq_base, 0, T >> 6, 2048 + kvh * 64, 2176 + kvh * 64, qt * 128 + (wave >> 2) * 64, 1536 + head * 64, 512 + head * 64, 0.f, mref, p.xn, lds, nullptr, nullptr);
+      else attn_unit<1, 2, 1, false>(p.big, 2304, seq_base, 0, T >> 6, 2048 + kvh * 64, 2176 + kvh * 64, qt * 128 + (wave >> 2) * 64, 1536 + head * 64, 512 + head * 64, 0.f, mref, p.xn, lds, nullptr, nullptr);
     } else {
-      const int v = u - 512, head = v >> 7, tok0 = (v & 127) * 256;
+      const int v = u - 512, vb = v & 255, xc = vb & 7, xi = vb >> 3;
+      const int head = (v >> 8) * 2 + (xc >> 2), tok0 = ((xc & 3) * 32 + xi) * 256;
       const int seq_base = (tok0 < PROMPT_T) ? 0 : (PROMPT_T + ((tok0 - PROMPT_T) / SAMPLE_T) * SAMPLE_T);
       const int T = (tok0 < PROMPT_T) ? PROMPT_T : SAMPLE_T;
       const int q0b = tok0 - seq_base;
@@ -609,14 +623,15 @@
 DI void attn_phase_l1(const Params& p, char* lds) {
   OPAQUE_TID(tid0);
   const int wave = tid0 >> 6;
-  for (int u = blockIdx.x; u < 2048; u += gridDim.x) {
-    const int kvh = u >> 9, tok0 = (u & 511) * 64;
+  for (int u = blockIdx.x; u < 1024; u += gridDim.x) {
+    const int ub = u & 255, xc = ub & 7, xi = ub >> 3;
+    const int kvh = u >> 8, tok0 = (xc * 32 + xi) * 128;
     const int seq_base = (tok0 < PROMPT_T) ? 0 : (PROMPT_T + ((tok0 - PROMPT_T) / SAMPLE_T) * SAMPLE_T);
     const int T = (tok0 < PROMPT_T) ? PROMPT_T : SAMPLE_T;
     const int q0 = tok0 - seq_base, head = kvh * 4 + (wave & 3);
     int kt0 = (q0 - 128) >> 6; if (kt0 < 0) kt0 = 0;
-    int kt1 = ((q0 + 63 + 128) >> 6) + 1; if (kt1 > (T >> 6)) kt1 = T >> 6;
-    attn_unit<2, 1, 1>(p.big, 1536, seq_base, kt0, kt1, 1024 + kvh * 64, 1280 + kvh * 64, q0 + (wave >> 2) * 32, head * 64, head * 64,
+    int kt1 = ((q0 + 127 + 128) >> 6) + 1; if (kt1 > (T >> 6)) kt1 = T >> 6;
+    attn_unit<2, 2, 1>(p.big, 1536, seq_base, kt0, kt1, 1024 + kvh * 64, 1280 + kvh * 64, q0 + (wave >> 2) * 64, head * 64, head * 64,
                        exp2f(-0.5f * (float)(head + 1)) * LOG2E, p.c_sink[head] * LOG2E, p.xn, lds, nullptr, nullptr);
   }
 }
@@ -687,7 +702,8 @@
   if (threadIdx.x == 0) (void)xb_add(&p.bar[XB_XCNT(xb.x)], 1u);
   convert_phase(p, 0, (float*)lds);
   init_phase(p);
-  grid.sync();
+  xcd_barrier(xb);
+  if (p.pad) grid.sync();
   for (int layer = 0; layer < 2; ++layer) {
     for (int f = 0; f < 2; ++f) {
       if (f == 1) {
@@ -744,7 +760,7 @@
   p.xn = (bf16_t*)(ws + 40 * MiB);
   p.big = (bf16_t*)(ws + 104 * MiB);
   p.ffn_chunks = (ws_size >= 283 * MiB) ? 1 : 2;
-  { const size_t tail = (p.ffn_chunks == 1 ? 280 : 250) * MiB; p.bar = (unsigned*)(ws + tail); p.ssq = (float*)(ws + tail + 65536); }
+  { const size_t tail = (p.ffn_chunks == 1 ? 280 : 250) * MiB; p.bar = (unsigned*)(ws + tail); p.ssq = (bf16_t*)(ws + tail + 65536); }
   p.h16 = (bf16_t*)d_out;
   hipMemsetAsync(p.bar, 0, XCD_BAR_WORDS * sizeof(unsigned), stream);
   p.pad = 0;
```

New measurement: 3.732 ms (median of 2 runs). No clear change (-1.7%).
